# Optimization experiments

Hardware: AMD Instinct MI355X
Metric: run time of the kernel (lower is better)

## Reference

```python
"""One inference step (DEPTH=2 layers) of a hybrid causal decoder trunk, run for a prompt group and a sample group that share the same weights.

Layer pattern (pre-RMSNorm, plain residual adds, no positional encoding):
  even layers: one combined input projection split into two parallel head groups,
      A = short gated convolution  y_A = B * dwconv3(C * h)
      B = Conformer conv module    GLU -> causal depthwise conv(31) -> LayerNorm(ch) -> swish
    outputs concatenated -> one output projection (which doubles as Conformer's last pointwise projection).
  odd layers: one combined input projection split into
      C = multi-scale causal pooling (4 channel groups, trailing windows 2/4/8/16, mean - token,
          per-group linear map, per-channel scale)
      D = chunked spatial gating unit (chunks of 128, u * (tril(W_s) LN(v) + b), 4 head groups)
    outputs concatenated -> one output projection.
  every layer: squared-ReLU MLP (4*D_MODEL). Final RMSNorm.

Inputs:
  x_prompt      (BATCH, SEQ, D_MODEL)          positions 0..SEQ-1
  x_sample      (DEC_BATCH, DEC_SEQ, D_MODEL)  positions PAST_LEN..PAST_LEN+DEC_SEQ-1
  state_conv_a  (N_EVEN, DEC_BATCH, K_A-1, W_A)      last 2 inputs of mixer A's conv
  state_conv_b  (N_EVEN, DEC_BATCH, K_B-1, W_B)      last 30 inputs of mixer B's conv
  state_pool    (N_ODD, DEC_BATCH, POOL_HIST, W_C)   last 15 inputs of mixer C's pooling
  weights (see setup_inputs).
Outputs (tuple):
  y_prompt            (BATCH, SEQ, D_MODEL)
  y_sample            (DEC_BATCH, DEC_SEQ, D_MODEL)
  new_conv_a_prompt   (N_EVEN, BATCH, K_A-1, W_A)
  new_conv_a_sample   (N_EVEN, DEC_BATCH, K_A-1, W_A)
  new_conv_b_prompt   (N_EVEN, BATCH, K_B-1, W_B)
  new_conv_b_sample   (N_EVEN, DEC_BATCH, K_B-1, W_B)
  new_pool_prompt     (N_ODD, BATCH, POOL_HIST, W_C)
  new_pool_sample     (N_ODD, DEC_BATCH, POOL_HIST, W_C)
  new_chunk_v_sample  (N_ODD, DEC_BATCH, DEC_SEQ, W_D)  normalised v rows of the open chunk
"""
import jax, jax.numpy as jnp
from jax import lax

D_MODEL = 1024
BATCH = 8
SEQ = 2048
DEPTH = 2
DEC_BATCH = 128
DEC_SEQ = 8
PAST_LEN = 16384

W_A = D_MODEL // 2
W_B = D_MODEL // 2
W_C = D_MODEL // 2
W_D = D_MODEL // 2
K_A = 3
K_B = 31
POOL_WINDOWS = (2, 4, 8, 16)
N_POOL_GROUPS = len(POOL_WINDOWS)
POOL_GROUP = W_C // N_POOL_GROUPS
POOL_HIST = max(POOL_WINDOWS) - 1
CHUNK = 128
N_SGU_GROUPS = 4
SGU_GROUP = W_D // N_SGU_GROUPS
D_FF = 4 * D_MODEL
N_EVEN = (DEPTH + 1) // 2
N_ODD = DEPTH // 2
EPS = 1e-6


def rms_norm(x, g):
    xf = x.astype(jnp.float32)
    y = xf * lax.rsqrt(jnp.mean(xf * xf, axis=-1, keepdims=True) + EPS)
    return (y * g.astype(jnp.float32)).astype(x.dtype)


def layer_norm(x, g, b):
    xf = x.astype(jnp.float32)
    mu = jnp.mean(xf, axis=-1, keepdims=True)
    xc = xf - mu
    y = xc * lax.rsqrt(jnp.mean(xc * xc, axis=-1, keepdims=True) + EPS)
    return (y * g.astype(jnp.float32) + b.astype(jnp.float32)).astype(x.dtype)


def causal_dwconv(xp, w):
    return lax.conv_general_dilated(
        xp, w[:, None, :], window_strides=(1,), padding='VALID',
        dimension_numbers=('NWC', 'WIO', 'NWC'), feature_group_count=xp.shape[-1])


def even_mixer(h, hist_a, hist_b, w_in, conv_a, conv_b, conv_b_bias, ln_g, ln_b, w_out):
    z = h @ w_in
    gate_b, gate_c, xa, ga, gb = jnp.split(
        z, [W_A, 2 * W_A, 3 * W_A, 3 * W_A + W_B], axis=-1)
    ua_p = jnp.concatenate([hist_a, gate_c * xa], axis=1)
    ya = gate_b * causal_dwconv(ua_p, conv_a)
    ub_p = jnp.concatenate([hist_b, ga * jax.nn.sigmoid(gb)], axis=1)
    cb = causal_dwconv(ub_p, conv_b) + conv_b_bias
    yb = jax.nn.silu(layer_norm(cb, ln_g, ln_b))
    y = jnp.concatenate([ya, yb], axis=-1) @ w_out
    return y, ua_p[:, -(K_A - 1):], ub_p[:, -(K_B - 1):]


def pool_mix(p, start_pos, w_pool, pool_scale):
    n, L, _ = p.shape
    T = L - POOL_HIST
    pf = p.astype(jnp.float32)
    cs = jnp.concatenate([jnp.zeros((n, 1, W_C), jnp.float32), jnp.cumsum(pf, axis=1)], axis=1)
    pos = jnp.arange(T, dtype=jnp.int32) + start_pos
    means = []
    for g, w in enumerate(POOL_WINDOWS):
        csg = cs[..., g * POOL_GROUP:(g + 1) * POOL_GROUP]
        wsum = csg[:, POOL_HIST + 1:] - csg[:, POOL_HIST + 1 - w:POOL_HIST + 1 - w + T]
        cnt = jnp.minimum(pos + 1, w).astype(jnp.float32)
        means.append(wsum / cnt[None, :, None])
    mean = jnp.stack(means, axis=2)
    tok = pf[:, POOL_HIST:].reshape(n, T, N_POOL_GROUPS, POOL_GROUP)
    d = (mean - tok).astype(p.dtype)
    y = jnp.einsum('btgc,gcd->btgd', d, w_pool).reshape(n, T, W_C)
    return y * pool_scale


def sgu_mix(u, v, w_s, b_s, ln_g, ln_b):
    n, T, _ = v.shape
    nc = -(-T // CHUNK)
    Tp = nc * CHUNK
    vn = layer_norm(v, ln_g, ln_b)
    vp = jnp.pad(vn, ((0, 0), (0, Tp - T), (0, 0))).reshape(n, nc, CHUNK, N_SGU_GROUPS, SGU_GROUP)
    mask = jnp.tril(jnp.ones((CHUNK, CHUNK), dtype=bool))
    wm = jnp.where(mask[None], w_s, 0)
    mixed = jnp.einsum('gts,bcsgd->bctgd', wm, vp) + b_s.T[None, None, :, :, None]
    mixed = mixed.reshape(n, Tp, W_D)[:, :T]
    return u * mixed, vn


def odd_mixer(h, hist_c, start_pos, w_in, w_pool, pool_scale, sgu_w, sgu_b, sgu_ln_g, sgu_ln_b, w_out):
    z = h @ w_in
    pc, u, v = jnp.split(z, [W_C, W_C + W_D], axis=-1)
    pc_p = jnp.concatenate([hist_c, pc], axis=1)
    yc = pool_mix(pc_p, start_pos, w_pool, pool_scale)
    yd, vn = sgu_mix(u, v, sgu_w, sgu_b, sgu_ln_g, sgu_ln_b)
    y = jnp.concatenate([yc, yd], axis=-1) @ w_out
    return y, pc_p[:, -POOL_HIST:], vn


def setup_inputs(seed: int = 0) -> dict:
    key = jax.random.key(seed)
    ks = iter(jax.random.split(key, 32))

    def nrm(shape, scale):
        return jax.random.normal(next(ks), shape, jnp.float32) * scale

    return {
        "x_prompt": nrm((BATCH, SEQ, D_MODEL), 1.0),
        "x_sample": nrm((DEC_BATCH, DEC_SEQ, D_MODEL), 1.0),
        "state_conv_a": nrm((N_EVEN, DEC_BATCH, K_A - 1, W_A), 1.0),
        "state_conv_b": nrm((N_EVEN, DEC_BATCH, K_B - 1, W_B), 0.5),
        "state_pool": nrm((N_ODD, DEC_BATCH, POOL_HIST, W_C), 1.0),
        "norm_mix": 1.0 + nrm((DEPTH, D_MODEL), 0.02),
        "norm_ffn": 1.0 + nrm((DEPTH, D_MODEL), 0.02),
        "ev_w_in": nrm((N_EVEN, D_MODEL, 3 * W_A + 2 * W_B), D_MODEL ** -0.5),
        "ev_conv_a": nrm((N_EVEN, K_A, W_A), K_A ** -0.5),
        "ev_conv_b": nrm((N_EVEN, K_B, W_B), K_B ** -0.5),
        "ev_conv_b_bias": nrm((N_EVEN, W_B), 0.02),
        "ev_ln_g": 1.0 + nrm((N_EVEN, W_B), 0.02),
        "ev_ln_b": nrm((N_EVEN, W_B), 0.02),
        "ev_w_out": nrm((N_EVEN, W_A + W_B, D_MODEL), (W_A + W_B) ** -0.5),
        "od_w_in": nrm((N_ODD, D_MODEL, W_C + 2 * W_D), D_MODEL ** -0.5),
        "od_pool_w": nrm((N_ODD, N_POOL_GROUPS, POOL_GROUP, POOL_GROUP), POOL_GROUP ** -0.5),
        "od_pool_scale": 1.0 + nrm((N_ODD, W_C), 0.1),
        "od_sgu_w": nrm((N_ODD, N_SGU_GROUPS, CHUNK, CHUNK), CHUNK ** -0.5),
        "od_sgu_b": 1.0 + nrm((N_ODD, N_SGU_GROUPS, CHUNK), 0.02),
        "od_sgu_ln_g": 1.0 + nrm((N_ODD, W_D), 0.02),
        "od_sgu_ln_b": nrm((N_ODD, W_D), 0.02),
        "od_w_out": nrm((N_ODD, W_C + W_D, D_MODEL), (W_C + W_D) ** -0.5),
        "ffn_w1": nrm((DEPTH, D_MODEL, D_FF), D_MODEL ** -0.5),
        "ffn_w2": nrm((DEPTH, D_FF, D_MODEL), D_FF ** -0.5),
        "norm_final": 1.0 + nrm((D_MODEL,), 0.02),
    }


def reference(x_prompt, x_sample, state_conv_a, state_conv_b, state_pool,
              norm_mix, norm_ffn, ev_w_in, ev_conv_a, ev_conv_b, ev_conv_b_bias,
              ev_ln_g, ev_ln_b, ev_w_out, od_w_in, od_pool_w, od_pool_scale,
              od_sgu_w, od_sgu_b, od_sgu_ln_g, od_sgu_ln_b, od_w_out,
              ffn_w1, ffn_w2, norm_final):

    def run(x, start_pos, hist_a, hist_b, hist_c):
        sa_l, sb_l, sc_l, v_l = [], [], [], []
        for l in range(DEPTH):
            i = l // 2
            h = rms_norm(x, norm_mix[l])
            if l % 2 == 0:
                y, sa, sb = even_mixer(h, hist_a[i], hist_b[i], ev_w_in[i], ev_conv_a[i],
                                       ev_conv_b[i], ev_conv_b_bias[i], ev_ln_g[i],
                                       ev_ln_b[i], ev_w_out[i])
                sa_l.append(sa)
                sb_l.append(sb)
            else:
                y, sc, vn = odd_mixer(h, hist_c[i], start_pos, od_w_in[i], od_pool_w[i],
                                      od_pool_scale[i], od_sgu_w[i], od_sgu_b[i],
                                      od_sgu_ln_g[i], od_sgu_ln_b[i], od_w_out[i])
                sc_l.append(sc)
                v_l.append(vn)
            x = x + y
            hf = rms_norm(x, norm_ffn[l])
            x = x + jnp.square(jax.nn.relu(hf @ ffn_w1[l])) @ ffn_w2[l]
        return (rms_norm(x, norm_final), jnp.stack(sa_l), jnp.stack(sb_l),
                jnp.stack(sc_l), jnp.stack(v_l))

    dt = x_prompt.dtype
    zeros_a = jnp.zeros((N_EVEN, BATCH, K_A - 1, W_A), dt)
    zeros_b = jnp.zeros((N_EVEN, BATCH, K_B - 1, W_B), dt)
    zeros_c = jnp.zeros((N_ODD, BATCH, POOL_HIST, W_C), dt)
    y_prompt, new_conv_a_prompt, new_conv_b_prompt, new_pool_prompt, _ = run(
        x_prompt, 0, zeros_a, zeros_b, zeros_c)
    y_sample, new_conv_a_sample, new_conv_b_sample, new_pool_sample, new_chunk_v_sample = run(
        x_sample, PAST_LEN, state_conv_a, state_conv_b, state_pool)
    return (y_prompt, y_sample, new_conv_a_prompt, new_conv_a_sample,
            new_conv_b_prompt, new_conv_b_sample, new_pool_prompt, new_pool_sample,
            new_chunk_v_sample)
```

## Files before the change

kernel.hip:

```cpp
#include <hip/hip_runtime.h>
#include <hip/hip_cooperative_groups.h>
#include <cstdio>
#include <cstdint>
namespace cg = cooperative_groups;
namespace pg8 {
#define PG8_LAS __attribute__((address_space(3)))
typedef unsigned short bf16_t;
typedef short bf16x8 __attribute__((ext_vector_type(8)));
typedef float f32x4 __attribute__((ext_vector_type(4)));
typedef unsigned u32x4 __attribute__((ext_vector_type(4)));
constexpr int BM = 256, BK = 64, HALF = 128, HTB = HALF * BK * 2  , STAGE_BYTES = 8 * HTB, NXCD = 8, WGM = 8;

__host__ __device__ __forceinline__ int lds_byte(int r, int c) { const int st = (r >> 4) * 2 + (c >> 5), rr = r & 15, cc = c & 31, ob = rr * 64 + cc * 2; return st * 1024 + (ob ^ (((ob >> 9) & 1) << 5)); }
__host__ __device__ __forceinline__ void stage_rc(int b, int& R, int& C) { const int st = b / 1024, sb = b % 1024, swz = sb ^ (((sb >> 9) & 1) << 5); R = (st >> 1) * 16 + swz / 64; C = (st & 1) * 32 + (swz % 64) / 2; }
__host__ __device__ __forceinline__ int perm32(int rho) { const int n = rho >> 4, i = rho & 15; return 8 * (i >> 2) + 4 * n + (i & 3); }

struct Unit { int pm, pn, k0, nt, sp, qa, qb; };
struct Gemm { const bf16_t* A; const bf16_t* Bt; int M, N, K, lda; size_t kstepA, tstepA; int asub; };

struct StaticOrder {
    int nM, nN, nwg, G, c, ntK;
    __host__ __device__ __forceinline__ void init(int M, int N, int K, int G_, int c_) { nM = M / BM; nN = N / BM; nwg = nM * nN; G = G_; c = c_; ntK = K / BK; }
    __host__ __device__ __forceinline__ void map(int L, Unit& u) const {
        int wgid = L; { const int q = nwg / NXCD, r = nwg % NXCD, xcd = wgid % NXCD, off = wgid / NXCD; wgid = (xcd < r ? xcd * (q + 1) : r * (q + 1) + (xcd - r) * q) + off; }
// ... 56 lines not shown
        for (int ai = 0; ai < 2; ++ai)
#pragma unroll
            for (int m = 0; m < 4; ++m) rsv[ai][m] = ss[row0 + ai * HALF + m * 16];
#pragma unroll
        for (int ai = 0; ai < 2; ++ai)
#pragma unroll
            for (int m = 0; m < 4; ++m) rsv[ai][m] = __builtin_amdgcn_rsqf(rsv[ai][m] * (1.0f / 1024.0f) + RMS_EPS);
#pragma unroll
        for (int ai = 0; ai < 2; ++ai)
#pragma unroll
            for (int m = 0; m < 4; ++m) {
                if (ai == 1 && !whole) continue;
                const int row = row0 + ai * HALF + m * 16;
                const float rs = rsv[ai][m];
                float s1 = 0.f, s2 = 0.f;
                bf16_t* rowp = BLK ? O + ((size_t)u.pm * (ldc >> 6) + (size_t)(col0 >> 6)) * 16384 + (size_t)((col0 >> 5) & 1) * 8192 + (size_t)(row - u.pm * BM) * 32 + (col0 & 31) : O + (size_t)row * ldc + col0;
#pragma unroll
                for (int bj = 0; bj < 2; ++bj) {
                    if (bj == 1 && !whole) continue;
                    f32x4 v0 = acc[ai][bj][m][0] * rs, v1 = acc[ai][bj][m][1] * rs;
                    if (ACT == 1) {
#pragma unroll
                        for (int j = 0; j < 4; ++j) { const float a = fmaxf(v0[j], 0.f), b = fmaxf(v1[j], 0.f); v0[j] = a * a; v1[j] = b * b; }
                    }
                    u32x4 w; w.x = cvt_pk_bf16(v0[0], v0[1]); w.y = cvt_pk_bf16(v0[2], v0[3]); w.z = cvt_pk_bf16(v1[0], v1[1]); w.w = cvt_pk_bf16(v1[2], v1[3]);
                    *(u32x4*)(rowp + (BLK ? bj * 2 * 16384 : bj * HALF)) = w;
                    if (STATS) { s1 += (v0[0] + v0[1]) + (v0[2] + v0[3]) + (v1[0] + v1[1]) + (v1[2] + v1[3]);
                        s2 += (v0[0] * v0[0] + v0[1] * v0[1]) + (v0[2] * v0[2] + v0[3] * v0[3]) + (v1[0] * v1[0] + v1[1] * v1[1]) + (v1[2] * v1[2] + v1[3] * v1[3]); }
                }
                if (STATS && u.pn >= stat_pn0) {
                    s1 += __shfl_xor(s1, 16); s1 += __shfl_xor(s1, 32); s2 += __shfl_xor(s2, 16); s2 += __shfl_xor(s2, 32);
                    if (fq == 0) { atomicAdd(st1 + row, s1); atomicAdd(st2 + row, s2); }
                }
            }
    }
};
struct EpiGate {
    static constexpr bool PERM = true, AFTER_DRAIN = false;
    bf16_t* O; const float* ss;
    __device__ __forceinline__ void operator()(const f32x4 (&acc)[2][2][4][2], const Unit& u, int wr, int wc, int fr, int fq) const {
        const int row0 = u.pm * BM + wr * 64 + fr, wcol = wc * 32 + 8 * fq;
        float rsv[2][4];
#pragma unroll
        for (int ai = 0; ai < 2; ++ai)
#pragma unroll
            for (int m = 0; m < 4; ++m) rsv[ai][m] = ss[row0 + ai * HALF + m * 16];
#pragma unroll
        for (int ai = 0; ai < 2; ++ai)
#pragma unroll
            for (int m = 0; m < 4; ++m) rsv[ai][m] = __builtin_amdgcn_rsqf(rsv[ai][m] * (1.0f / 1024.0f) + RMS_EPS);
#pragma unroll
        for (int ai = 0; ai < 2; ++ai)
#pragma unroll
            for (int m = 0; m < 4; ++m) {
                const int row = row0 + ai * HALF + m * 16;
                const float rs = rsv[ai][m];
                bf16_t* rowp = O + (size_t)row * 1536;
                const f32x4 a0 = acc[ai][0][m][0] * rs, a1 = acc[ai][0][m][1] * rs, b0 = acc[ai][1][m][0] * rs, b1 = acc[ai][1][m][1] * rs;
                if (u.pn < 2) {
                    u32x4 w; w.x = cvt_pk_bf16(a0[0], a0[1]); w.y = cvt_pk_bf16(a0[2], a0[3]); w.z = cvt_pk_bf16(a1[0], a1[1]); w.w = cvt_pk_bf16(a1[2], a1[3]);
                    *(u32x4*)(rowp + u.pn * 256 + wcol) = w;
                    w.x = cvt_pk_bf16(b0[0], b0[1]); w.y = cvt_pk_bf16(b0[2], b0[3]); w.z = cvt_pk_bf16(b1[0], b1[1]); w.w = cvt_pk_bf16(b1[2], b1[3]);
                    *(u32x4*)(rowp + u.pn * 256 + 128 + wcol) = w;
                } else {
                    f32x4 r0, r1;
                    if (u.pn < 6) { r0 = a0 * b0; r1 = a1 * b1; }
                    else {
#pragma unroll
                        for (int j = 0; j < 4; ++j) { r0[j] = a0[j] * __builtin_amdgcn_rcpf(1.0f + __expf(-b0[j])); r1[j] = a1[j] * __builtin_amdgcn_rcpf(1.0f + __expf(-b1[j])); }
                    }
                    u32x4 w; w.x = cvt_pk_bf16(r0[0], r0[1]); w.y = cvt_pk_bf16(r0[2], r0[3]); w.z = cvt_pk_bf16(r1[0], r1[1]); w.w = cvt_pk_bf16(r1[2], r1[3]);
                    *(u32x4*)(rowp + (u.pn < 6 ? 512 + (u.pn - 2) * 128 : 1024 + (u.pn - 6) * 128) + wcol) = w;
                }
            }
    }
};
template <bool FUSE> struct EpiResid {
    static constexpr bool PERM = true, AFTER_DRAIN = false;
    bf16_t* xb; float* xout; float* ss; float* part;
    const float* gfin; unsigned* cnt;
    __device__ __forceinline__ void operator()(const f32x4 (&acc)[2][2][4][2], const Unit& u, int wr, int wc, int fr, int fq) const {
        const int row0 = u.pm * BM + wr * 64 + fr, col0 = u.pn * BM + wc * 32 + 8 * fq;
        if (u.sp >= 0) {
            float* pb = part + ((size_t)u.sp * 1024 + (row0 - 16384)) * 1024 + col0;
#pragma unroll
            for (int ai = 0; ai < 2; ++ai)
#pragma unroll
                for (int m = 0; m < 4; ++m)
#pragma unroll
                    for (int bj = 0; bj < 2; ++bj) { float* q = pb + (size_t)(ai * HALF + m * 16) * 1024 + bj * HALF; *(f32x4*)q = acc[ai][bj][m][0]; *(f32x4*)(q + 4) = acc[ai][bj][m][1]; }
            return;
        }
        if (FUSE) {
            f32x4 (&a)[2][2][4][2] = const_cast<f32x4 (&)[2][2][4][2]>(acc);
#pragma unroll
            for (int ai = 0; ai < 2; ++ai)
#pragma unroll
                for (int m = 0; m < 4; ++m) {
                    const int row = row0 + ai * HALF + m * 16;
                    const bf16_t* xr = xb + (size_t)row * 1024 + col0;
                    float part_ss = 0.f;
#pragma unroll
                    for (int bj = 0; bj < 2; ++bj) {
                        const u32x4 o = *(const u32x4*)(xr + bj * HALF);
                        f32x4 v0 = a[ai][bj][m][0], v1 = a[ai][bj][m][1];
                        v0[0] += __uint_as_float(o.x << 16); v0[1] += __uint_as_float(o.x & 0xffff0000u); v0[2] += __uint_as_float(o.y << 16); v0[3] += __uint_as_float(o.y & 0xffff0000u);
                        v1[0] += __uint_as_float(o.z << 16); v1[1] += __uint_as_float(o.z & 0xffff0000u); v1[2] += __uint_as_float(o.w << 16); v1[3] += __uint_as_float(o.w & 0xffff0000u);
                        a[ai][bj][m][0] = v0; a[ai][bj][m][1] = v1;
                        part_ss += (v0[0] * v0[0] + v0[1] * v0[1]) + (v0[2] * v0[2] + v0[3] * v0[3]) + (v1[0] * v1[0] + v1[1] * v1[1]) + (v1[2] * v1[2] + v1[3] * v1[3]);
                    }
                    part_ss += __shfl_xor(part_ss, 16); part_ss += __shfl_xor(part_ss, 32);
                    if (fq == 0) { const float old = atomicAdd(ss + row, part_ss); asm volatile("" :: "v"(old)); }
                    __builtin_amdgcn_sched_barrier(0);
                }
            asm volatile("s_waitcnt vmcnt(0)" ::: "memory");
            __syncthreads();
            if (threadIdx.x == 0) {
                unsigned* c = cnt + 64 * u.pm;
                __hip_atomic_fetch_add(c, 1u, __ATOMIC_RELAXED, __HIP_MEMORY_SCOPE_AGENT);
                unsigned spins = 0;
                while (__hip_atomic_load(c, __ATOMIC_RELAXED, __HIP_MEMORY_SCOPE_AGENT) < 4u && ++spins < (1u << 22)) __builtin_amdgcn_s_sleep(2);
            }
            __syncthreads();
#pragma unroll
            for (int ai = 0; ai < 2; ++ai)
#pragma unroll
                for (int m = 0; m < 4; ++m) {
                    const int row = row0 + ai * HALF + m * 16;
                    const float ssv = atomicAdd(ss + row, 0.0f);
                    const float rs = __builtin_amdgcn_rsqf(ssv * (1.0f / 1024.0f) + RMS_EPS);
#pragma unroll
                    for (int bj = 0; bj < 2; ++bj) {
                        const f32x4 g0 = *(const f32x4*)(gfin + col0 + bj * HALF), g1 = *(const f32x4*)(gfin + col0 + bj * HALF + 4);
                        float* xo = xout + (size_t)row * 1024 + col0 + bj * HALF;
                        *(f32x4*)xo = a[ai][bj][m][0] * rs * g0; *(f32x4*)(xo + 4) = a[ai][bj][m][1] * rs * g1;
                    }
                    __builtin_amdgcn_sched_barrier(0);
                }
            return;
        }
        u32x4 xo[2][4][2];
#pragma unroll
        for (int ai = 0; ai < 2; ++ai)
#pragma unroll
            for (int m = 0; m < 4; ++m)
#pragma unroll
                for (int bj = 0; bj < 2; ++bj) xo[ai][m][bj] = *(const u32x4*)(xb + (size_t)(row0 + ai * HALF + m * 16) * 1024 + col0 + bj * HALF);
#pragma unroll
        for (int ai = 0; ai < 2; ++ai)
#pragma unroll
            for (int m = 0; m < 4; ++m) {
                const int row = row0 + ai * HALF + m * 16;
                bf16_t* xr = xb + (size_t)row * 1024 + col0;
                float part_ss = 0.f;
#pragma unroll
                for (int bj = 0; bj < 2; ++bj) {
                    const u32x4 o = xo[ai][m][bj];
                    f32x4 v0 = acc[ai][bj][m][0], v1 = acc[ai][bj][m][1];
                    v0[0] += __uint_as_float(o.x << 16); v0[1] += __uint_as_float(o.x & 0xffff0000u); v0[2] += __uint_as_float(o.y << 16); v0[3] += __uint_as_float(o.y & 0xffff0000u);
                    v1[0] += __uint_as_float(o.z << 16); v1[1] += __uint_as_float(o.z & 0xffff0000u); v1[2] += __uint_as_float(o.w << 16); v1[3] += __uint_as_float(o.w & 0xffff0000u);
                    if (xout) { float* xo = xout + (size_t)row * 1024 + col0 + bj * HALF; *(f32x4*)xo = v0; *(f32x4*)(xo + 4) = v1; }
                    else { u32x4 w; w.x = cvt_pk_bf16(v0[0], v0[1]); w.y = cvt_pk_bf16(v0[2], v0[3]); w.z = cvt_pk_bf16(v1[0], v1[1]); w.w = cvt_pk_bf16(v1[2], v1[3]); *(u32x4*)(xr + bj * HALF) = w; }
                    part_ss += (v0[0] * v0[0] + v0[1] * v0[1]) + (v0[2] * v0[2] + v0[3] * v0[3]) + (v1[0] * v1[0] + v1[1] * v1[1]) + (v1[2] * v1[2] + v1[3] * v1[3]);
                }
                part_ss += __shfl_xor(part_ss, 16); part_ss += __shfl_xor(part_ss, 32);
                if (fq == 0) atomicAdd(ss + row, part_ss);
            }
    }
};
template <class Epi, class Sched, bool ALIGN_EPI = false, bool SP2 = false>
__device__ __forceinline__ void gemm_phase(PG8_LAS unsigned char* lds, const Gemm g, const Sched& S, const Epi& E) {
    int tid_ = threadIdx.x; asm volatile("" : "+v"(tid_));
    const int tid = tid_, wid = __builtin_amdgcn_readfirstlane(tid >> 6), lane = tid & 63, wr = wid >> 2, wc = wid & 3, fr = lane & 15, fq = lane >> 4;
// ... 234 lines not shown
    const int ks = lane >> 4, n4 = (lane & 15) * 4;
    f32x4 v[16];
#pragma unroll
    for (int i = 0; i < 16; ++i) v[i] = *(const f32x4*)(W + (size_t)(k0 + 4 * i + ks) * N + n0 + n4);
    if (gain) {
#pragma unroll
        for (int i = 0; i < 16; ++i) v[i] = v[i] * gain[k0 + 4 * i + ks];
    }
#pragma unroll
    for (int i = 0; i < 16; ++i) { LAS float* d = scr + (4 * i + ks) * 65 + n4; d[0] = v[i][0]; d[1] = v[i][1]; d[2] = v[i][2]; d[3] = v[i][3]; }
    asm volatile("s_waitcnt lgkmcnt(0)" ::: "memory");
    const int c = lane & 7;
#pragma unroll
    for (int j = 0; j < 8; ++j) { const int n = (lane >> 3) + 8 * j; const LAS float* q = scr + (8 * c) * 65 + n;
        v4u o; o.x = pk2(q[0 * 65], q[1 * 65]); o.y = pk2(q[2 * 65], q[3 * 65]); o.z = pk2(q[4 * 65], q[5 * 65]); o.w = pk2(q[6 * 65], q[7 * 65]);
        *(v4u*)(WT + (size_t)(nd0 + n) * ldwt + koff + k0 + 8 * c) = o; }
    asm volatile("s_waitcnt lgkmcnt(0)" ::: "memory");
}
template <int PART>
__device__ __forceinline__ void phase_prologue_late(const Params& p, LAS unsigned char* lds, int cu0) {
    int tid_ = threadIdx.x; asm volatile("" : "+v"(tid_)); const int tid = tid_, lane = tid & 63, wave = __builtin_amdgcn_readfirstlane(tid >> 6);
    if ((int)blockIdx.x < cu0) return;
    const int nb = gridDim.x - cu0, gw = (blockIdx.x - cu0) * 8 + wave, NGW = nb * 8;
    LAS float* scr = (LAS float*)(lds + wave * 16640);
    unsigned char* ws = p.ws;
    constexpr int I_W1 = 16 * 64, I_W2 = 64 * 16, I_IN1 = 16 * 24, I_OUT1 = 8 * 16;
    if (PART == 1) {
        for (int it = gw; it < 16 * 16 + I_W1 + I_IN1 + I_OUT1; it += NGW) {
            int r = it;
            if (r < 16 * 16) { p0_transpose_item(p.in[13], D, (bf16*)(ws + WS_WOUT0), D, 0, nullptr, scr, r, lane); continue; } r -= 16 * 16;
            if (r < I_W1) { p0_transpose_item(p.in[22], FF, (bf16*)(ws + WS_W1_0), D, 0, p.in[6], scr, r, lane); continue; } r -= I_W1;
            if (r < I_IN1) { p0_transpose_item(p.in[14], NZ1, (bf16*)(ws + WS_WIN1), D, 0, p.in[5] + D, scr, r, lane); continue; } r -= I_IN1;
            p0_transpose_item(p.in[21] + (size_t)512 * D, D, (bf16*)(ws + WS_WOUT1), D, 512, nullptr, scr, r, lane);
        }
        return;
    }
    if (PART == 3) {
        for (int it = gw; it < I_W1 + I_W2; it += NGW) {
            int r = it;
            if (r < I_W1) { p0_transpose_item(p.in[22] + (size_t)D * FF, FF, (bf16*)(ws + WS_W1_1), D, 0, p.in[6] + D, scr, r, lane); continue; } r -= I_W1;
            p0_transpose_item(p.in[23] + (size_t)D * FF, D, (bf16*)(ws + WS_W2_1), FF, 0, nullptr, scr, r, lane);
        }
        return;
    }
    for (int it = gw; it < I_W2; it += NGW) p0_transpose_item(p.in[23], D, (bf16*)(ws + WS_W2_0), FF, 0, nullptr, scr, it, lane);
    {
        const float* Wp = p.in[15]; const float* sc = p.in[16]; const float* Wo = p.in[21]; bf16* WT = (bf16*)(ws + WS_WOUT1);
        for (int it = gw; it < 1024; it += NGW) {
            const int g = it >> 8, cb = (it >> 4) & 15, nb2 = it & 15, n = nb2 * 64 + lane;
            float acc[8];
#pragma unroll
            for (int i = 0; i < 8; ++i) acc[i] = 0.f;
            const float* wp = Wp + ((size_t)g * 128 + cb * 8) * 128;
            for (int d0 = 0; d0 < 128; d0 += 16) {
                float wv[16];
#pragma unroll
                for (int dd = 0; dd < 16; ++dd) wv[dd] = Wo[(size_t)(g * 128 + d0 + dd) * D + n];
#pragma unroll
                for (int dd = 0; dd < 16; ++dd) { const float w = wv[dd] * sc[g * 128 + d0 + dd];
#pragma unroll
                    for (int i = 0; i < 8; ++i) acc[i] += wp[i * 128 + d0 + dd] * w; }
            }
            *(v4u*)(WT + (size_t)n * D + g * 128 + cb * 8) = pack8(acc);
        }
    }
    {
        const float* Wsg = p.in[17]; bf16* o = (bf16*)(ws + WS_SGUW);
        for (int i = (blockIdx.x - cu0) * 512 + tid; i < 4 * 128 * 128 / 2; i += nb * 512) {
            const int e = 2 * i, t = (e >> 7) & 127, s2 = e & 127;
            const float a = (s2 <= t) ? Wsg[e] : 0.f, b = (s2 + 1 <= t) ? Wsg[e + 1] : 0.f;
            ((unsigned*)o)[i] = pk2(a, b);
        }
    }
}
__device__ __forceinline__ void phase_prologue(const Params& p, LAS unsigned char* lds) {
    int tid_ = threadIdx.x; asm volatile("" : "+v"(tid_)); const int tid = tid_, lane = tid & 63, wave = __builtin_amdgcn_readfirstlane(tid >> 6);
    const int gw = blockIdx.x * 8 + wave, NGW = gridDim.x * 8;
    LAS float* scr = (LAS float*)(lds + wave * 16640);
    unsigned char* ws = p.ws;
    for (int it = gw; it < 16 * 40; it += NGW) p0_transpose_item<true>(p.in[7], NZ0, (bf16*)(ws + WS_WIN0), D, 0, p.in[5], scr, it, lane);
    { float* ss = (float*)(ws + WS_SS); for (int i = blockIdx.x * 512 + tid; i < 6 * M; i += gridDim.x * 512) ss[M + i] = 0.f; }
    {
        float* ss0 = (float*)(ws + WS_SS); bf16* XB = (bf16*)(ws + WS_XB);
        f32x4 v[2][4], vn[2][4];
#pragma unroll
        for (int h = 0; h < 2; ++h) { const int m = gw + h * NGW;
            if (m < M) { const float* xr = (m < MP) ? p.in[0] + (size_t)m * D : p.in[1] + (size_t)(m - MP) * D;
#pragma unroll
                for (int j = 0; j < 4; ++j) v[h][j] = *((const f32x4*)xr + lane + 64 * j); } }
        for (int m0 = gw; m0 < M; m0 += 2 * NGW) {
#pragma unroll
            for (int h = 0; h < 2; ++h) { const int m = m0 + 2 * NGW + h * NGW;
                if (m < M) { const float* xr = (m < MP) ? p.in[0] + (size_t)m * D : p.in[1] + (size_t)(m - MP) * D;
#pragma unroll
                    for (int j = 0; j < 4; ++j) vn[h][j] = *((const f32x4*)xr + lane + 64 * j); } }
#pragma unroll
            for (int h = 0; h < 2; ++h) { const int m = m0 + h * NGW;
                if (m < M) { float sq = 0.f; unsigned long long* o8 = (unsigned long long*)(XB + (size_t)m * D) + lane;
#pragma unroll
                    for (int j = 0; j < 4; ++j) { const f32x4 w = v[h][j]; sq += (w[0] * w[0] + w[1] * w[1]) + (w[2] * w[2] + w[3] * w[3]);
                        o8[64 * j] = (unsigned long long)pk2(w[0], w[1]) | ((unsigned long long)pk2(w[2], w[3]) << 32); }
                    sq = wave_sum(sq);
                    if (lane == 0) ss0[m] = sq; } }
#pragma unroll
            for (int h = 0; h < 2; ++h)
#pragma unroll
                for (int j = 0; j < 4; ++j) v[h][j] = vn[h][j];
        }
    }
}

__device__ __forceinline__ void phase_mixer0(const Params& p, LAS unsigned char* lds) {
    int tid_ = threadIdx.x; asm volatile("" : "+v"(tid_)); const int tid = tid_, lane = tid & 63, wave = __builtin_amdgcn_readfirstlane(tid >> 6);
    const bf16* Z = (const bf16*)(p.ws + WS_Z); bf16* Y = (bf16*)(p.ws + WS_YMIX);
    const float* st_a = p.in[2]; const float* st_b = p.in[3]; const float* cwa = p.in[8]; const float* cwb = p.in[9];
    const float* lng = p.in[11]; const float* lnb = p.in[12];
    float* o_ca_p = p.out + OUT_CA_P; float* o_ca_s = p.out + OUT_CA_S; float* o_cb_p = p.out + OUT_CB_P; float* o_cb_s = p.out + OUT_CB_S;
    LAS unsigned short* ub = (LAS unsigned short*)lds; LAS float* cb = (LAS float*)(lds + 63488);
    float wb[31];
#pragma unroll
    for (int k = 0; k < 31; ++k) wb[k] = cwb[k * 512 + tid];
    const float bias = p.in[10][tid];
    const int c8 = lane * 8;
    for (int unit = blockIdx.x; unit < 640; unit += gridDim.x) {
        const bool samp = unit >= 512;
        const int seq = samp ? unit - 512 : unit >> 6, t0 = samp ? 0 : (unit & 63) * 32, nout = samp ? 8 : 32;
        const long rowbase = samp ? (long)MP + seq * 8 : (long)seq * SEQ + t0;
        for (int j = wave; j < (samp ? 38 : 62); j += 8) {
            const int tt = t0 - 30 + j;
            float v[8];
            if (j < nout + 30 && tt >= 0) {
                unpack8(*(const v4u*)(Z + (rowbase + (tt - t0)) * NZ1 + 1024 + c8), v);
            } else if (samp && j < 30) {
                load8f(st_b + ((size_t)seq * 30 + j) * 512 + c8, v);
            } else {
#pragma unroll
                for (int i = 0; i < 8; ++i) v[i] = 0.f;
            }
            *(LAS v4u*)(ub + j * 512 + c8) = pack8(v);
            if (!samp) { if (tt >= SEQ - 30) store8f(o_cb_p + ((size_t)seq * 30 + (tt - (SEQ - 30))) * 512 + c8, v); }
            else if (j >= 8 && j < 38) store8f(o_cb_s + ((size_t)seq * 30 + (j - 8)) * 512 + c8, v);
        }
        __syncthreads();
        if (!samp) {
            float acc[32];
#pragma unroll
            for (int t = 0; t < 32; ++t) acc[t] = bias;
#pragma unroll
            for (int j = 0; j < 62; ++j) {
                const float v = __uint_as_float((unsigned)ub[j * 512 + tid] << 16);
#pragma unroll
                for (int t = 0; t < 32; ++t) { if (j - t >= 0 && j - t <= 30) acc[t] += v * wb[j - t]; }
            }
#pragma unroll
            for (int t = 0; t < 32; ++t) cb[t * 512 + tid] = acc[t];
        } else {
            float acc[8];
#pragma unroll
            for (int t = 0; t < 8; ++t) acc[t] = bias;
#pragma unroll
            for (int j = 0; j < 38; ++j) {
                const float v = __uint_as_float((unsigned)ub[j * 512 + tid] << 16);
#pragma unroll
                for (int t = 0; t < 8; ++t) { if (j - t >= 0 && j - t <= 30) acc[t] += v * wb[j - t]; }
            }
#pragma unroll
            for (int t = 0; t < 8; ++t) cb[t * 512 + tid] = acc[t];
        }
        __syncthreads();
        {
            float g8[8], b8[8]; load8f(lng + c8, g8); load8f(lnb + c8, b8);
            for (int i = 0; i < 4; ++i) {
                const int t = wave * 4 + i;
                if (t < nout) {
                    const f32x4 a = *(const LAS f32x4*)(cb + t * 512 + c8), b = *(const LAS f32x4*)(cb + t * 512 + c8 + 4);
                    float x[8] = {a[0], a[1], a[2], a[3], b[0], b[1], b[2], b[3]};
                    float s = 0.f;
#pragma unroll
                    for (int q = 0; q < 8; ++q) s += x[q];
                    const float mean = wave_sum(s) * (1.f / 512.f);
                    float s2 = 0.f;
#pragma unroll
                    for (int q = 0; q < 8; ++q) { x[q] -= mean; s2 += x[q] * x[q]; }
                    const float rstd = __builtin_amdgcn_rsqf(wave_sum(s2) * (1.f / 512.f) + EPS);
#pragma unroll
                    for (int q = 0; q < 8; ++q) { const float y = x[q] * rstd * g8[q] + b8[q]; x[q] = y * sigmoidf_fast(y); }
                    *(v4u*)(Y + (size_t)(rowbase + t) * D + 512 + c8) = pack8(x);
                }
            }
        }
// ... 105 lines not shown
#pragma unroll
                for (int n = 0; n < 8; ++n) {
                    const int col = g * 128 + n * 16 + 4 * fq; const v2u uw = *(const v2u*)(Z + (row0 + t) * NZ1 + 512 + col);
                    const float u0 = __uint_as_float(uw.x << 16), u1 = __uint_as_float(uw.x & 0xffff0000u), u2 = __uint_as_float(uw.y << 16), u3 = __uint_as_float(uw.y & 0xffff0000u);
                    v2u o; o.x = pk2(u0 * (acc[n][0] + bs), u1 * (acc[n][1] + bs)); o.y = pk2(u2 * (acc[n][2] + bs), u3 * (acc[n][3] + bs));
                    *(v2u*)(Y + (row0 + t) * D + 512 + col) = o;
                }
            }
            if (g == 0) pool_prompt<2>(Z, Y, o_pl_p, seq, ch, g, wave, lane);
            else if (g == 1) pool_prompt<4>(Z, Y, o_pl_p, seq, ch, g, wave, lane);
            else if (g == 2) pool_prompt<8>(Z, Y, o_pl_p, seq, ch, g, wave, lane);
            else pool_prompt<16>(Z, Y, o_pl_p, seq, ch, g, wave, lane);
            __syncthreads();
        } else {
            const int b = unit - 512, t = wave, c8 = lane * 8, g = lane >> 4;
            const size_t row = (size_t)MP + b * 8 + t; const bf16* zr = Z + row * NZ1;
            {
                float x[8], g8[8], b8[8]; unpack8(*(const v4u*)(zr + 1024 + c8), x); load8f(lng + c8, g8); load8f(lnb + c8, b8);
                float s = 0.f;
#pragma unroll
                for (int q = 0; q < 8; ++q) s += x[q];
                const float mean = wave_sum(s) * (1.f / 512.f); float s2 = 0.f;
#pragma unroll
                for (int q = 0; q < 8; ++q) { x[q] -= mean; s2 += x[q] * x[q]; }
                const float rstd = __builtin_amdgcn_rsqf(wave_sum(s2) * (1.f / 512.f) + EPS);
#pragma unroll
                for (int q = 0; q < 8; ++q) x[q] = x[q] * rstd * g8[q] + b8[q];
                store8f(o_v_s + ((size_t)b * 8 + t) * 512 + c8, x);
                *(LAS f32x4*)(vns + t * 512 + c8) = (f32x4){x[0], x[1], x[2], x[3]}; *(LAS f32x4*)(vns + t * 512 + c8 + 4) = (f32x4){x[4], x[5], x[6], x[7]};
            }
            __syncthreads();
            {
                float mx[8]; const float bs = sgb[g * 128 + t];
#pragma unroll
                for (int q = 0; q < 8; ++q) mx[q] = bs;
                for (int s = 0; s <= t; ++s) {
                    const float w = sgw[(size_t)g * 16384 + t * 128 + s];
                    const f32x4 a = *(const LAS f32x4*)(vns + s * 512 + c8), c = *(const LAS f32x4*)(vns + s * 512 + c8 + 4);
                    mx[0] += w * a[0]; mx[1] += w * a[1]; mx[2] += w * a[2]; mx[3] += w * a[3]; mx[4] += w * c[0]; mx[5] += w * c[1]; mx[6] += w * c[2]; mx[7] += w * c[3];
                }
                float u[8]; unpack8(*(const v4u*)(zr + 512 + c8), u);
#pragma unroll
                for (int q = 0; q < 8; ++q) u[q] *= mx[q];
                *(v4u*)(Y + row * D + 512 + c8) = pack8(u);
            }
            {
                const int W = 2 << g; float S[8];
#pragma unroll
                for (int q = 0; q < 8; ++q) S[q] = 0.f;
#pragma nounroll
                for (int i = 0; i < W; ++i) {
                    const int tt = t - i; float f[8];
                    if (tt >= 0) unpack8(*(const v4u*)(Z + ((size_t)MP + b * 8 + tt) * NZ1 + c8), f); else load8f(st_pool + ((size_t)b * 15 + 15 + tt) * 512 + c8, f);
#pragma unroll
                    for (int q = 0; q < 8; ++q) S[q] += f[q];
                }
                float cur[8]; unpack8(*(const v4u*)(zr + c8), cur); const float inv = 1.0f / (float)W;
#pragma unroll
                for (int q = 0; q < 8; ++q) S[q] = S[q] * inv - cur[q];
                *(v4u*)(Y + row * D + c8) = pack8(S);
                for (int j = wave; j < 15; j += 8) {
                    float f[8];
                    if (j < 7) load8f(st_pool + ((size_t)b * 15 + 8 + j) * 512 + c8, f); else unpack8(*(const v4u*)(Z + ((size_t)MP + b * 8 + (j - 7)) * NZ1 + c8), f);
                    store8f(o_pl_s + ((size_t)b * 15 + j) * 512 + c8, f);
                }
            }
            __syncthreads();
        }
    }
}

template <bool FINAL>
__device__ __forceinline__ void sample_fixup(const Params& p, int S, float* ss_s, const float* gf) {
    int tid_ = threadIdx.x; asm volatile("" : "+v"(tid_)); const int tid = tid_, lane = tid & 63, wave = tid >> 6;
    const int gw = blockIdx.x * 8 + wave, NGW = gridDim.x * 8;
    const float* part = (const float*)(p.ws + WS_PART); bf16* XB = (bf16*)(p.ws + WS_XB) + (size_t)MP * D; float* xo = p.out + (size_t)MP * D;
    for (int r = gw; r < MS; r += NGW) {
        f32x4 v[4];
        unsigned long long* o8 = (unsigned long long*)(XB + (size_t)r * D) + lane;
#pragma unroll
        for (int j = 0; j < 4; ++j) { const unsigned long long w = o8[64 * j]; const unsigned lo = (unsigned)w, hi = (unsigned)(w >> 32);
            v[j] = (f32x4){__uint_as_float(lo << 16), __uint_as_float(lo & 0xffff0000u), __uint_as_float(hi << 16), __uint_as_float(hi & 0xffff0000u)}; }
        for (int sp = 0; sp < S; ++sp) {
            const f32x4* pr = (const f32x4*)(part + ((size_t)sp * MS + r) * D) + lane;
#pragma unroll
            for (int j = 0; j < 4; ++j) v[j] += pr[64 * j];
        }
        float s = 0.f;
#pragma unroll
        for (int j = 0; j < 4; ++j) s += (v[j][0] * v[j][0] + v[j][1] * v[j][1]) + (v[j][2] * v[j][2] + v[j][3] * v[j][3]);
        s = wave_sum(s);
        if (!FINAL) {
#pragma unroll
            for (int j = 0; j < 4; ++j) o8[64 * j] = (unsigned long long)pk2(v[j][0], v[j][1]) | ((unsigned long long)pk2(v[j][2], v[j][3]) << 32);
            if (lane == 0) ss_s[r] = s;
        } else {
            const float rs = __builtin_amdgcn_rsqf(s * (1.f / 1024.f) + EPS);
#pragma unroll
            for (int j = 0; j < 4; ++j) *((f32x4*)(xo + (size_t)r * D) + lane + 64 * j) = v[j] * rs * *((const f32x4*)gf + lane + 64 * j);
        }
    }
}
__device__ __forceinline__ void phase_final(const Params& p) {
    int tid_ = threadIdx.x; asm volatile("" : "+v"(tid_)); const int tid = tid_, lane = tid & 63, wave = tid >> 6;
    const int gw = blockIdx.x * 8 + wave, NGW = gridDim.x * 8;
    const float* ss4 = (const float*)(p.ws + WS_SS) + 4 * (size_t)M; const float* gf = p.in[24];
    f32x4 g4[4];
#pragma unroll
    for (int j = 0; j < 4; ++j) g4[j] = *((const f32x4*)gf + lane + 64 * j);
    const bf16* XB = (const bf16*)(p.ws + WS_XB);
    for (int m0 = gw; m0 < MP; m0 += 8 * NGW) {
        unsigned long long w[8][4]; float ssv[8];
#pragma unroll
        for (int k = 0; k < 8; ++k) { const int m = m0 + k * NGW;
            if (m < MP) { ssv[k] = ss4[m]; const unsigned long long* x8 = (const unsigned long long*)(XB + (size_t)m * D) + lane;
#pragma unroll
                for (int j = 0; j < 4; ++j) w[k][j] = x8[64 * j]; } }
#pragma unroll
        for (int k = 0; k < 8; ++k) { const int m = m0 + k * NGW;
            if (m < MP) { const float rs = __builtin_amdgcn_rsqf(ssv[k] * (1.f / 1024.f) + EPS); f32x4* xr = (f32x4*)(p.out + (size_t)m * D) + lane;
#pragma unroll
                for (int j = 0; j < 4; ++j) { const unsigned lo = (unsigned)w[k][j], hi = (unsigned)(w[k][j] >> 32);
                    const f32x4 v = (f32x4){__uint_as_float(lo << 16), __uint_as_float(lo & 0xffff0000u), __uint_as_float(hi << 16), __uint_as_float(hi & 0xffff0000u)};
                    xr[64 * j] = v * rs * g4[j]; } } }
    }
    sample_fixup<true>(p, S_FFN2, nullptr, gf);
}

template <int layer>
__device__ __forceinline__ void run_layer(const Params& p, LAS unsigned char* lds, const XcdBarrier& xbar, const int lo, const int hi) {
#define IN(k) (lo <= (k) && (k) < hi)
#define SEAM(k) do { if (lo <= (k) && (k) + 1 < hi) xcd_barrier(xbar); } while (0)
    unsigned char* ws = p.ws;
    float* ssb = (float*)(ws + WS_SS);
    bf16* XB = (bf16*)(ws + WS_XB); bf16* Zb = (bf16*)(ws + WS_Z); bf16* Yb = (bf16*)(ws + WS_YMIX); bf16* Hb = (bf16*)(ws + WS_H);
        const int pb = 1 + 7 * layer;
        const bf16* Win = (const bf16*)(ws + (layer ? WS_WIN1 : WS_WIN0)); const bf16* Wout = (const bf16*)(ws + (layer ? WS_WOUT1 : WS_WOUT0));
        const bf16* W1 = (const bf16*)(ws + (layer ? WS_W1_1 : WS_W1_0)); const bf16* W2 = (const bf16*)(ws + (layer ? WS_W2_1 : WS_W2_0));
        const int NZ = layer ? NZ1 : NZ0;
        float* ss_in = ssb + (size_t)(2 * layer) * M; float* ss_mid = ss_in + M; float* ss_out = ss_mid + M;
        float* part = (float*)(ws + WS_PART);
        if (IN(pb)) {
            pg8::Gemm g{XB, Win, M, NZ, D, D, 128, (size_t)256 * D * 2, 0}; pg8::StaticOrder S; S.init(M, NZ, D, gridDim.x, blockIdx.x);
            if constexpr (layer == 0) { pg8::EpiGate E{Zb, ss_in}; pg8::gemm_phase<pg8::EpiGate, pg8::StaticOrder, true, true>(lds, g, S, E); }
            else { pg8::EpiScaleBf16<0, false, true> E{Zb, NZ, ss_in, ssb + (size_t)5 * M, ssb + (size_t)6 * M, 4};
                pg8::gemm_phase<pg8::EpiScaleBf16<0, false, true>, pg8::StaticOrder, true, true>(lds, g, S, E); }
            if (layer == 0) {
                const int G = gridDim.x, nu = (M / 256) * (NZ0 / 256), rounds = (nu + G - 1) / G; int full = nu - (rounds - 1) * G; if (full >= G) full = 0;
                phase_prologue_late<1>(p, lds, full);
            } else {
                const int G = gridDim.x, nu = (M / 256) * (NZ1 / 256), rounds = (nu + G - 1) / G; int full = nu - (rounds - 1) * G; if (full >= G) full = 0;
                phase_prologue_late<3>(p, lds, full);
            }
        }
        SEAM(pb);
        if (IN(pb + 1)) { if (layer == 0) phase_mixer0(p, lds); else phase_mixer1(p, lds); }
        SEAM(pb + 1);
        if (IN(pb + 2)) {
            pg8::Gemm g{Yb, Wout, M, D, D, D, 128, (size_t)256 * D * 2, 0}; pg8::ResidOrder S; S.init(D, S_OUT, gridDim.x, blockIdx.x);
            pg8::EpiResid<false> E{XB, nullptr, ss_mid, part, nullptr, nullptr};
            pg8::gemm_phase<pg8::EpiResid<false>, pg8::ResidOrder, true, true>(lds, g, S, E);
        }
        SEAM(pb + 2);
        if (IN(pb + 4)) {
            {
                sample_fixup<false>(p, S_OUT, ss_mid + MP, nullptr);
                asm volatile("s_waitcnt vmcnt(0)" ::: "memory");
                __syncthreads();
                if (threadIdx.x == 0) {
                    __builtin_amdgcn_fence(__ATOMIC_RELEASE, "agent");
                    asm volatile("s_waitcnt vmcnt(0)" ::: "memory");
                    __hip_atomic_fetch_add((unsigned*)(ws + WS_BAR + 16384 + 4096 * layer), 1u, __ATOMIC_RELAXED, __HIP_MEMORY_SCOPE_AGENT);
                }
            }
            pg8::Gemm g{XB, W1, M, FF, D, D, 128, (size_t)256 * D * 2, 0};
            pg8::EpiScaleBf16<1, true> E{Hb, FF, ss_mid, nullptr, nullptr, 0};
            if constexpr (layer == 0) {
                pg8::FixOrder S; S.init(M, FF, D, gridDim.x, blockIdx.x); S.cnt = (const unsigned*)(ws + WS_BAR + 16384 + 4096 * layer); S.need = gridDim.x;
                pg8::gemm_phase<pg8::EpiScaleBf16<1, true>, pg8::FixOrder, true, true>(lds, g, S, E);
            } else {
                pg8::QuarterOrder S; S.initq(FF, D, gridDim.x, blockIdx.x); S.cnt = (const unsigned*)(ws + WS_BAR + 16384 + 4096 * layer); S.need = gridDim.x;
                pg8::gemm_phase<pg8::EpiScaleBf16<1, true>, pg8::QuarterOrder, true, true>(lds, g, S, E);
            }
            if (layer == 0) {
                const int G = gridDim.x, nu = (M / 256) * (FF / 256), rounds = (nu + G - 1) / G; int full = nu - (rounds - 1) * G; if (full >= G) full = 0;
                phase_prologue_late<2>(p, lds, full);
            }
        }
        SEAM(pb + 4);
        if (IN(pb + 5)) {
            pg8::Gemm g{Hb, W2, M, D, FF, 32, 32768, (size_t)64 * 32768, 1}; pg8::ResidOrder S; S.init(FF, S_FFN2, gridDim.x, blockIdx.x);
            pg8::EpiResid<false> E{XB, nullptr, ss_out, part, nullptr, nullptr};
            pg8::gemm_phase<pg8::EpiResid<false>, pg8::ResidOrder, true, true>(lds, g, S, E);
        }
        SEAM(pb + 5);
        if (layer == 0) { if (IN(pb + 6)) sample_fixup<false>(p, S_FFN2, ss_out + MP, nullptr); SEAM(pb + 6); }
#undef IN
#undef SEAM
}
__global__ void __launch_bounds__(512, 2) mega_fwd(Params p) {
    extern __shared__ __attribute__((aligned(16))) unsigned char lds_raw[];
    LAS unsigned char* lds = (LAS unsigned char*)lds_raw;
    cg::grid_group grid = cg::this_grid();
    const int lo = p.ph_lo, hi = p.ph_hi;
    volatile LAS unsigned* bst = (volatile LAS unsigned*)(lds + LDS_BYTES - 16);
    if (threadIdx.x < 2) bst[threadIdx.x] = 0u;
    __syncthreads();
// ... 47 lines not shown
```

Before: 948.6 us.

## Store split-K partials as bf16 and simplify prologue/final row loops

Split-K partial sums for the sample rows are now written and read as packed bf16 instead of fp32, halving the traffic of that scratch buffer. The prologue's software-pipelined prefetch of the next row pair is removed in favour of a simple load-then-process loop. The final RMSNorm loop drops its 8-row batched loads and handles one row per iteration. Rounding partials to bf16 loses accuracy in the reduction, and dropping the prefetch and batching may reduce memory-level parallelism.

```diff
diff --git a/kernel.hip b/kernel.hip
--- a/kernel.hip
+++ b/kernel.hip
@@ -162,13 +162,15 @@
     __device__ __forceinline__ void operator()(const f32x4 (&acc)[2][2][4][2], const Unit& u, int wr, int wc, int fr, int fq) const {
         const int row0 = u.pm * BM + wr * 64 + fr, col0 = u.pn * BM + wc * 32 + 8 * fq;
         if (u.sp >= 0) {
-            float* pb = part + ((size_t)u.sp * 1024 + (row0 - 16384)) * 1024 + col0;
+            bf16_t* pb = (bf16_t*)part + ((size_t)u.sp * 1024 + (row0 - 16384)) * 1024 + col0;
 #pragma unroll
             for (int ai = 0; ai < 2; ++ai)
 #pragma unroll
                 for (int m = 0; m < 4; ++m)
 #pragma unroll
-                    for (int bj = 0; bj < 2; ++bj) { float* q = pb + (size_t)(ai * HALF + m * 16) * 1024 + bj * HALF; *(f32x4*)q = acc[ai][bj][m][0]; *(f32x4*)(q + 4) = acc[ai][bj][m][1]; }
+                    for (int bj = 0; bj < 2; ++bj) { const f32x4 v0 = acc[ai][bj][m][0], v1 = acc[ai][bj][m][1];
+                        u32x4 w; w.x = cvt_pk_bf16(v0[0], v0[1]); w.y = cvt_pk_bf16(v0[2], v0[3]); w.z = cvt_pk_bf16(v1[0], v1[1]); w.w = cvt_pk_bf16(v1[2], v1[3]);
+                        *(u32x4*)(pb + (size_t)(ai * HALF + m * 16) * 1024 + bj * HALF) = w; }
             return;
         }
         if (FUSE) {
@@ -569,30 +571,21 @@
     { float* ss = (float*)(ws + WS_SS); for (int i = blockIdx.x * 512 + tid; i < 6 * M; i += gridDim.x * 512) ss[M + i] = 0.f; }
     {
         float* ss0 = (float*)(ws + WS_SS); bf16* XB = (bf16*)(ws + WS_XB);
-        f32x4 v[2][4], vn[2][4];
-#pragma unroll
-        for (int h = 0; h < 2; ++h) { const int m = gw + h * NGW;
-            if (m < M) { const float* xr = (m < MP) ? p.in[0] + (size_t)m * D : p.in[1] + (size_t)(m - MP) * D;
-#pragma unroll
-                for (int j = 0; j < 4; ++j) v[h][j] = *((const f32x4*)xr + lane + 64 * j); } }
         for (int m0 = gw; m0 < M; m0 += 2 * NGW) {
-#pragma unroll
-            for (int h = 0; h < 2; ++h) { const int m = m0 + 2 * NGW + h * NGW;
+            f32x4 v[2][4];
+#pragma unroll
+            for (int h = 0; h < 2; ++h) { const int m = m0 + h * NGW;
                 if (m < M) { const float* xr = (m < MP) ? p.in[0] + (size_t)m * D : p.in[1] + (size_t)(m - MP) * D;
 #pragma unroll
-                    for (int j = 0; j < 4; ++j) vn[h][j] = *((const f32x4*)xr + lane + 64 * j); } }
+                    for (int j = 0; j < 4; ++j) v[h][j] = *((const f32x4*)xr + lane + 64 * j); } }
 #pragma unroll
             for (int h = 0; h < 2; ++h) { const int m = m0 + h * NGW;
-                if (m < M) { float sq = 0.f; unsigned long long* o8 = (unsigned long long*)(XB + (size_t)m * D) + lane;
-#pragma unroll
-                    for (int j = 0; j < 4; ++j) { const f32x4 w = v[h][j]; sq += (w[0] * w[0] + w[1] * w[1]) + (w[2] * w[2] + w[3] * w[3]);
+                if (m < M) { float s = 0.f; unsigned long long* o8 = (unsigned long long*)(XB + (size_t)m * D) + lane;
+#pragma unroll
+                    for (int j = 0; j < 4; ++j) { const f32x4 w = v[h][j]; s += (w[0] * w[0] + w[1] * w[1]) + (w[2] * w[2] + w[3] * w[3]);
                         o8[64 * j] = (unsigned long long)pk2(w[0], w[1]) | ((unsigned long long)pk2(w[2], w[3]) << 32); }
-                    sq = wave_sum(sq);
-                    if (lane == 0) ss0[m] = sq; } }
-#pragma unroll
-            for (int h = 0; h < 2; ++h)
-#pragma unroll
-                for (int j = 0; j < 4; ++j) v[h][j] = vn[h][j];
+                    s = wave_sum(s);
+                    if (lane == 0) ss0[m] = s; } }
         }
     }
 }
@@ -864,9 +857,10 @@
         for (int j = 0; j < 4; ++j) { const unsigned long long w = o8[64 * j]; const unsigned lo = (unsigned)w, hi = (unsigned)(w >> 32);
             v[j] = (f32x4){__uint_as_float(lo << 16), __uint_as_float(lo & 0xffff0000u), __uint_as_float(hi << 16), __uint_as_float(hi & 0xffff0000u)}; }
         for (int sp = 0; sp < S; ++sp) {
-            const f32x4* pr = (const f32x4*)(part + ((size_t)sp * MS + r) * D) + lane;
-#pragma unroll
-            for (int j = 0; j < 4; ++j) v[j] += pr[64 * j];
+            const unsigned long long* pr = (const unsigned long long*)((const bf16*)part + ((size_t)sp * MS + r) * D) + lane;
+#pragma unroll
+            for (int j = 0; j < 4; ++j) { const unsigned long long w = pr[64 * j]; const unsigned lo = (unsigned)w, hi = (unsigned)(w >> 32);
+                v[j] += (f32x4){__uint_as_float(lo << 16), __uint_as_float(lo & 0xffff0000u), __uint_as_float(hi << 16), __uint_as_float(hi & 0xffff0000u)}; }
         }
         float s = 0.f;
 #pragma unroll
@@ -891,20 +885,14 @@
 #pragma unroll
     for (int j = 0; j < 4; ++j) g4[j] = *((const f32x4*)gf + lane + 64 * j);
     const bf16* XB = (const bf16*)(p.ws + WS_XB);
-    for (int m0 = gw; m0 < MP; m0 += 8 * NGW) {
-        unsigned long long w[8][4]; float ssv[8];
-#pragma unroll
-        for (int k = 0; k < 8; ++k) { const int m = m0 + k * NGW;
-            if (m < MP) { ssv[k] = ss4[m]; const unsigned long long* x8 = (const unsigned long long*)(XB + (size_t)m * D) + lane;
-#pragma unroll
-                for (int j = 0; j < 4; ++j) w[k][j] = x8[64 * j]; } }
-#pragma unroll
-        for (int k = 0; k < 8; ++k) { const int m = m0 + k * NGW;
-            if (m < MP) { const float rs = __builtin_amdgcn_rsqf(ssv[k] * (1.f / 1024.f) + EPS); f32x4* xr = (f32x4*)(p.out + (size_t)m * D) + lane;
-#pragma unroll
-                for (int j = 0; j < 4; ++j) { const unsigned lo = (unsigned)w[k][j], hi = (unsigned)(w[k][j] >> 32);
-                    const f32x4 v = (f32x4){__uint_as_float(lo << 16), __uint_as_float(lo & 0xffff0000u), __uint_as_float(hi << 16), __uint_as_float(hi & 0xffff0000u)};
-                    xr[64 * j] = v * rs * g4[j]; } } }
+    for (int m = gw; m < MP; m += NGW) {
+        const float rs = __builtin_amdgcn_rsqf(ss4[m] * (1.f / 1024.f) + EPS);
+        const unsigned long long* x8 = (const unsigned long long*)(XB + (size_t)m * D) + lane;
+        f32x4* xr = (f32x4*)(p.out + (size_t)m * D) + lane;
+#pragma unroll
+        for (int j = 0; j < 4; ++j) { const unsigned long long w = x8[64 * j]; const unsigned lo = (unsigned)w, hi = (unsigned)(w >> 32);
+            const f32x4 v = (f32x4){__uint_as_float(lo << 16), __uint_as_float(lo & 0xffff0000u), __uint_as_float(hi << 16), __uint_as_float(hi & 0xffff0000u)};
+            xr[64 * j] = v * rs * g4[j]; }
     }
     sample_fixup<true>(p, S_FFN2, nullptr, gf);
 }
```

New measurement: 925.0 us. 2.5% less time.
